# Optimization experiments

Measured on AMD Instinct MI355X. Metric: run time of the kernel, lower is better.

## Reference

```python
"""Hybrid bidirectional encoder trunk: two interleaved layers.

Layer i uses token mixer (i mod 2): 0 -> multi-head latent attention (MLA, low-rank
compressed q / kv with a decoupled shared rotary key), 1 -> grouped-query attention
(GQA) with per-head QK RMSNorm and 2-D axial rotary positions. In every layer the
active token mixer runs in parallel with a 4-head cross-attention head group into
256 memory tokens; both groups read ONE combined input projection and are merged by
concatenation into ONE output projection. Each layer then applies a dense SwiGLU FFN.
All attention is bidirectional (no masks).

Inputs:  x (BATCH, SEQ, D_MODEL) float32, mem (BATCH, 256, D_MODEL) float32, weights.
Output:  (BATCH, SEQ, D_MODEL)
"""
import jax, jax.numpy as jnp
from jax import lax

D_MODEL = 1024
BATCH = 8
SEQ = 8192
DEPTH = 2

GRID_W = 64
ROPE_THETA = 10000.0
Q_BLOCK = 128
EPS = 1e-6
N_MIXERS = 2

N_MEM = 256
MEM_HEADS = 4
MEM_HEAD_DIM = 128
MEM_W = MEM_HEADS * MEM_HEAD_DIM

MLA_HEADS = 8
MLA_Q_RANK = 384
MLA_KV_RANK = 256
MLA_NOPE = 128
MLA_ROPE = 64
MLA_V = 128
MLA_IN_W = MLA_Q_RANK + MLA_KV_RANK + MLA_ROPE

GQA_HEADS = 8
GQA_KV_HEADS = 2
GQA_HEAD_DIM = 128
GQA_Q_W = GQA_HEADS * GQA_HEAD_DIM
GQA_KV_W = GQA_KV_HEADS * GQA_HEAD_DIM
GQA_IN_W = GQA_Q_W + 2 * GQA_KV_W

MIX_W = MLA_HEADS * MLA_V + MEM_W

D_FF = -(-8 * D_MODEL // (3 * 256)) * 256


def _rmsnorm(x, g):
    x32 = x.astype(jnp.float32)
    y = x32 * lax.rsqrt(jnp.mean(x32 * x32, axis=-1, keepdims=True) + EPS)
    return (y * g.astype(jnp.float32)).astype(x.dtype)


def _axial_rope_tables(seq, dim, dtype):
    """cos/sin for 2-D axial rotary: first dim/2 dims -> row, last dim/2 -> column."""
    rows = seq // GRID_W
    row = jnp.repeat(jnp.arange(rows, dtype=jnp.float32), GRID_W)
    col = jnp.tile(jnp.arange(GRID_W, dtype=jnp.float32), rows)
    axis_dim = dim // 2
    inv = ROPE_THETA ** (-jnp.arange(0, axis_dim, 2, dtype=jnp.float32) / axis_dim)
    ang_r = row[:, None] * inv
    ang_c = col[:, None] * inv
    tabs = (jnp.cos(ang_r), jnp.sin(ang_r), jnp.cos(ang_c), jnp.sin(ang_c))
    return tuple(t[:, None, :].astype(dtype) for t in tabs)


def _rope_1d(x, cos, sin):
    x1, x2 = jnp.split(x, 2, axis=-1)
    return jnp.concatenate([x1 * cos - x2 * sin, x2 * cos + x1 * sin], axis=-1)


def _apply_axial_rope(x, tabs):
    cos_r, sin_r, cos_c, sin_c = tabs
    xr, xc = jnp.split(x, 2, axis=-1)
    return jnp.concatenate([_rope_1d(xr, cos_r, sin_r), _rope_1d(xc, cos_c, sin_c)], axis=-1)


def _blocked_attention(q_parts, k_parts, v, scale):
    """Bidirectional softmax attention swept over 128-query blocks.

    q_parts: list of (B,S,H,d_i); k_parts: list of (B,S,Hk,d_i) or (B,S,d_i) (shared over heads);
    v: (B,S,Hk,Dv); H = Hk * G, query head h uses kv head h // G. Returns (B,S,H,Dv).
    """
    B, S, Hk, Dv = v.shape
    H = q_parts[0].shape[2]
    G = H // Hk
    nb = S // Q_BLOCK
    qb = tuple(q.reshape(B, nb, Q_BLOCK, Hk, G, q.shape[-1]).transpose(1, 0, 2, 3, 4, 5)
               for q in q_parts)

    def one_block(qs):
        s = None
        for qp, kp in zip(qs, k_parts):
            eq = 'bqkgd,bskd->bkgqs' if kp.ndim == 4 else 'bqkgd,bsd->bkgqs'
            t = jnp.einsum(eq, qp, kp, preferred_element_type=jnp.float32)
            s = t if s is None else s + t
        p = jax.nn.softmax(s * scale, axis=-1).astype(v.dtype)
        return jnp.einsum('bkgqs,bskd->bqkgd', p, v)

    out = lax.map(one_block, qb)
    return out.transpose(1, 0, 2, 3, 4, 5).reshape(B, S, H, Dv)


def _mla_mixer(p, q_a_norm, w_q_b, kv_a_norm, w_kv_b, q_norm, k_norm, rope):
    B, S, _ = p.shape
    c_q = p[..., :MLA_Q_RANK]
    c_kv = p[..., MLA_Q_RANK:MLA_Q_RANK + MLA_KV_RANK]
    k_pe = p[..., MLA_Q_RANK + MLA_KV_RANK:]
    q = (_rmsnorm(c_q, q_a_norm) @ w_q_b).reshape(B, S, MLA_HEADS, MLA_NOPE + MLA_ROPE)
    kv = (_rmsnorm(c_kv, kv_a_norm) @ w_kv_b).reshape(B, S, MLA_HEADS, MLA_NOPE + MLA_V)
    q_nope = _rmsnorm(q[..., :MLA_NOPE], q_norm[:MLA_NOPE])
    q_pe = _apply_axial_rope(_rmsnorm(q[..., MLA_NOPE:], q_norm[MLA_NOPE:]), rope)
    k_nope = _rmsnorm(kv[..., :MLA_NOPE], k_norm[:MLA_NOPE])
    v = kv[..., MLA_NOPE:]
    k_pe = _apply_axial_rope(_rmsnorm(k_pe, k_norm[MLA_NOPE:])[:, :, None, :], rope)[:, :, 0, :]
    out = _blocked_attention([q_nope, q_pe], [k_nope, k_pe], v,
                             (MLA_NOPE + MLA_ROPE) ** -0.5)
    return out.reshape(B, S, MLA_HEADS * MLA_V)


def _gqa_mixer(p, q_norm, k_norm, rope):
    B, S, _ = p.shape
    q = p[..., :GQA_Q_W].reshape(B, S, GQA_HEADS, GQA_HEAD_DIM)
    k = p[..., GQA_Q_W:GQA_Q_W + GQA_KV_W].reshape(B, S, GQA_KV_HEADS, GQA_HEAD_DIM)
    v = p[..., GQA_Q_W + GQA_KV_W:].reshape(B, S, GQA_KV_HEADS, GQA_HEAD_DIM)
    q = _apply_axial_rope(_rmsnorm(q, q_norm), rope)
    k = _apply_axial_rope(_rmsnorm(k, k_norm), rope)
    out = _blocked_attention([q], [k], v, GQA_HEAD_DIM ** -0.5)
    return out.reshape(B, S, GQA_Q_W)


def _memory_attention(q, mem_n, w_kv, q_norm, k_norm):
    B, S, _ = q.shape
    M = mem_n.shape[1]
    q = _rmsnorm(q.reshape(B, S, MEM_HEADS, MEM_HEAD_DIM), q_norm)
    kv = (mem_n @ w_kv).reshape(B, M, 2, MEM_HEADS, MEM_HEAD_DIM)
    k = _rmsnorm(kv[:, :, 0], k_norm)
    v = kv[:, :, 1]
    s = jnp.einsum('bqhd,bmhd->bhqm', q, k, preferred_element_type=jnp.float32)
    p = jax.nn.softmax(s * (MEM_HEAD_DIM ** -0.5), axis=-1).astype(v.dtype)
    return jnp.einsum('bhqm,bmhd->bqhd', p, v).reshape(B, S, MEM_W)


def _swiglu(h, w_gate_up, w_down):
    gu = h @ w_gate_up
    g, u = gu[..., :D_FF], gu[..., D_FF:]
    return (jax.nn.silu(g) * u) @ w_down


def setup_inputs(seed: int = 0) -> dict:
    key = jax.random.key(seed)
    ks = iter(jax.random.split(key, 32))
    n_mla = (DEPTH + 1) // 2
    n_gqa = DEPTH // 2

    def w(shape, fan_in):
        return jax.random.normal(next(ks), shape, jnp.float32) * (fan_in ** -0.5)

    def gain(shape):
        return 1.0 + 0.05 * jax.random.normal(next(ks), shape, jnp.float32)

    return {
        "x": jax.random.normal(next(ks), (BATCH, SEQ, D_MODEL), jnp.float32),
        "mem": jax.random.normal(next(ks), (BATCH, N_MEM, D_MODEL), jnp.float32),
        "mem_norm": gain((D_MODEL,)),
        "norm_mix": gain((DEPTH, D_MODEL)),
        "norm_ffn": gain((DEPTH, D_MODEL)),
        "w_out": w((DEPTH, MIX_W, D_MODEL), MIX_W),
        "w_mem_kv": w((DEPTH, D_MODEL, 2 * MEM_W), D_MODEL),
        "memq_norm": gain((DEPTH, MEM_HEAD_DIM)),
        "memk_norm": gain((DEPTH, MEM_HEAD_DIM)),
        "w_gate_up": w((DEPTH, D_MODEL, 2 * D_FF), D_MODEL),
        "w_down": w((DEPTH, D_FF, D_MODEL), D_FF),
        "mla_w_in": w((n_mla, D_MODEL, MLA_IN_W + MEM_W), D_MODEL),
        "mla_q_a_norm": gain((n_mla, MLA_Q_RANK)),
        "mla_w_q_b": w((n_mla, MLA_Q_RANK, MLA_HEADS * (MLA_NOPE + MLA_ROPE)), MLA_Q_RANK),
        "mla_kv_a_norm": gain((n_mla, MLA_KV_RANK)),
        "mla_w_kv_b": w((n_mla, MLA_KV_RANK, MLA_HEADS * (MLA_NOPE + MLA_V)), MLA_KV_RANK),
        "mla_q_norm": gain((n_mla, MLA_NOPE + MLA_ROPE)),
        "mla_k_norm": gain((n_mla, MLA_NOPE + MLA_ROPE)),
        "gqa_w_in": w((n_gqa, D_MODEL, GQA_IN_W + MEM_W), D_MODEL),
        "gqa_q_norm": gain((n_gqa, GQA_HEAD_DIM)),
        "gqa_k_norm": gain((n_gqa, GQA_HEAD_DIM)),
    }


def reference(x, mem, mem_norm, norm_mix, norm_ffn, w_out, w_mem_kv, memq_norm, memk_norm,
              w_gate_up, w_down, mla_w_in, mla_q_a_norm, mla_w_q_b, mla_kv_a_norm, mla_w_kv_b,
              mla_q_norm, mla_k_norm, gqa_w_in, gqa_q_norm, gqa_k_norm):
    S = x.shape[1]
    rope_mla = _axial_rope_tables(S, MLA_ROPE, x.dtype)
    rope_gqa = _axial_rope_tables(S, GQA_HEAD_DIM, x.dtype)
    mem_n = _rmsnorm(mem, mem_norm)
    for i in range(DEPTH):
        j = i // N_MIXERS
        h = _rmsnorm(x, norm_mix[i])
        if i % N_MIXERS == 0:
            proj = h @ mla_w_in[j]
            mix = _mla_mixer(proj[..., :MLA_IN_W], mla_q_a_norm[j], mla_w_q_b[j],
                             mla_kv_a_norm[j], mla_w_kv_b[j], mla_q_norm[j], mla_k_norm[j],
                             rope_mla)
            q_mem = proj[..., MLA_IN_W:]
        else:
            proj = h @ gqa_w_in[j]
            mix = _gqa_mixer(proj[..., :GQA_IN_W], gqa_q_norm[j], gqa_k_norm[j], rope_gqa)
            q_mem = proj[..., GQA_IN_W:]
        mem_out = _memory_attention(q_mem, mem_n, w_mem_kv[i], memq_norm[i], memk_norm[i])
        x = x + jnp.concatenate([mix, mem_out], axis=-1) @ w_out[i]
        x = x + _swiglu(_rmsnorm(x, norm_ffn[i]), w_gate_up[i], w_down[i])
    return x
```

## Files before the change

kernel.hip:

```cpp
#include <hip/hip_runtime.h>
#include <hip/hip_cooperative_groups.h>
#include <cstdio>
#include <cstdint>
namespace cg = cooperative_groups;

#ifndef MK_ONE_LAUNCH
#define MK_ONE_LAUNCH 1
#endif

typedef unsigned short bf16_t;
typedef short bf16x8 __attribute__((ext_vector_type(8)));
typedef short s16x4 __attribute__((ext_vector_type(4)));
typedef float f32x4 __attribute__((ext_vector_type(4)));
typedef float f32x16 __attribute__((ext_vector_type(16)));
typedef unsigned u32x4 __attribute__((ext_vector_type(4)));
typedef unsigned u32x2 __attribute__((ext_vector_type(2)));
#define LAS __attribute__((address_space(3)))

constexpr int NTOK = 65536, SEQ = 8192, DM = 1024, DFF = 2816, NMEMROWS = 2048;
constexpr float EPS = 1e-6f;
constexpr float LOG2_THETA = 13.287712379549449f;
constexpr float INV2PI = 0.15915494309189535f;
constexpr size_t MiB = 1ull << 20;
constexpr size_t WS_WT_IN0 = 0;
constexpr size_t WS_WT_QB = WS_WT_IN0 + 1280ull * 1024 * 2;
constexpr size_t WS_WT_KVB = WS_WT_QB + 1536ull * 384 * 2;
constexpr size_t WS_WT_OUT = WS_WT_KVB + 2048ull * 256 * 2;
constexpr size_t WS_WT_MEMKV = WS_WT_OUT + 2ull * 1024 * 1536 * 2;
constexpr size_t WS_WT_GU = WS_WT_MEMKV + 2ull * 1024 * 1024 * 2;
constexpr size_t WS_WT_DN = WS_WT_GU + 2ull * 5632 * 1024 * 2;
constexpr size_t WS_WT_IN1 = WS_WT_DN + 2ull * 1024 * 2816 * 2;
constexpr size_t WS_WT_END = WS_WT_IN1 + 2048ull * 1024 * 2;
static_assert(WS_WT_END <= 56 * MiB, "weights region");
constexpr size_t WS_MEMN = 56 * MiB;
constexpr size_t WS_MEMKV = 60 * MiB;
constexpr size_t WS_HM = 72 * MiB;
constexpr size_t WS_R = 264 * MiB;
constexpr size_t WS_Q = WS_R + 160 * MiB;
constexpr size_t WS_KV = WS_Q + 192 * MiB;
constexpr size_t WS_END = WS_KV + 256 * MiB;

struct Params { const float* in[21]; float* out; unsigned char* ws; int ph_lo, ph_hi; };

__device__ __forceinline__ float bf2f(bf16_t v) { return __uint_as_float(((unsigned)v) << 16); }
__device__ __forceinline__ bf16_t f2bf(float f) { unsigned u = __float_as_uint(f); u += 0x7FFFu + ((u >> 16) & 1u); return (bf16_t)(u >> 16); }
__device__ __forceinline__ unsigned cvtpk(float lo, float hi) { unsigned r; asm volatile("v_cvt_pk_bf16_f32 %0, %1, %2" : "=v"(r) : "v"(lo), "v"(hi)); return r; }
__device__ __forceinline__ float wave_sum(float v) {
#pragma unroll
  for (int o = 32; o > 0; o >>= 1) v += __shfl_xor(v, o, 64);
  return v;
}

__device__ __forceinline__ int opaque_tid() { int t = threadIdx.x; asm volatile("" : "+v"(t)); return t; }

namespace pg8 {
constexpr int BM = 256, BK = 64, HALF = 128, HTB = HALF * BK * 2, STAGE_BYTES = 8 * HTB, NXCD = 8, WGM = 8;
__device__ __forceinline__ int lds_byte(int r, int c) { const int st = (r >> 4) * 2 + (c >> 5), rr = r & 15, cc = c & 31, ob = rr * 64 + cc * 2; return st * 1024 + (ob ^ (((ob >> 9) & 1) << 5)); }
__device__ __forceinline__ void stage_rc(int b, int& R, int& C) { const int st = b / 1024, sb = b % 1024, swz = sb ^ (((sb >> 9) & 1) << 5); R = (st >> 1) * 16 + swz / 64; C = (st & 1) * 32 + (swz % 64) / 2; }
__device__ __forceinline__ int perm32(int rho) { const int n = rho >> 4, i = rho & 15; return 8 * (i >> 2) + 4 * n + (i & 3); }
struct Unit { int pm, pn; };
struct Gemm { const bf16_t* A; const bf16_t* Bt; int M, N, K, lda; };
struct StaticOrder {
  int nM, nN, nwg, G, c;
  __device__ void init(int M, int N, int G_, int c_) { nM = M / BM; nN = N / BM; nwg = nM * nN; G = G_; c = c_; }
  __device__ bool next(int i, Unit& u) const {
    const long L = (long)i * G + c; if (L >= nwg) return false;
    int wgid = (int)L; { const int q = nwg / NXCD, r = nwg % NXCD, xcd = wgid % NXCD, off = wgid / NXCD; wgid = (xcd < r ? xcd * (q + 1) : r * (q + 1) + (xcd - r) * q) + off; }
    const int nig = WGM * nN, gid = wgid / nig, fm = gid * WGM, gsz = (nM - fm) < WGM ? (nM - fm) : WGM;
    u.pm = fm + ((wgid % nig) % gsz); u.pn = (wgid % nig) / gsz; return true;
  }
};

struct EpiBf16 {
  static constexpr bool PERM = true;
  bf16_t* O; int ldc;
  __device__ __forceinline__ void operator()(const f32x4 (&acc)[2][2][4][2], const Unit& u, int wr, int wc, int fr, int fq) const {
    const int row0 = u.pm * BM + wr * 64 + fr, col0 = u.pn * BM + wc * 32 + 8 * fq;
#pragma unroll
    for (int ai = 0; ai < 2; ++ai)
#pragma unroll
      for (int m = 0; m < 4; ++m) { bf16_t* rowp = O + (size_t)(row0 + ai * HALF + m * 16) * ldc + col0;
#pragma unroll
        for (int bj = 0; bj < 2; ++bj) { const f32x4 v0 = acc[ai][bj][m][0], v1 = acc[ai][bj][m][1];
          u32x4 w; w.x = cvtpk(v0[0], v0[1]); w.y = cvtpk(v0[2], v0[3]); w.z = cvtpk(v1[0], v1[1]); w.w = cvtpk(v1[2], v1[3]);
          *(u32x4*)(rowp + bj * HALF) = w; } }
  }
};
struct EpiResF32 {
  static constexpr bool PERM = false;
  float* out; const float* res;
  __device__ __forceinline__ void operator()(const f32x4 (&acc)[2][2][4][2], const Unit& u, int wr, int wc, int fr, int fq) const {
    const int row0 = u.pm * BM + wr * 64 + fr, col0 = u.pn * BM + wc * 32 + 4 * fq;
#pragma unroll
    for (int ai = 0; ai < 2; ++ai)
#pragma unroll
      for (int m = 0; m < 4; ++m) { const size_t off = (size_t)(row0 + ai * HALF + m * 16) * DM + col0;
#pragma unroll
        for (int bj = 0; bj < 2; ++bj)
#pragma unroll
          for (int n = 0; n < 2; ++n) { const f32x4 r = *(const f32x4*)(res + off + bj * HALF + n * 16); *(f32x4*)(out + off + bj * HALF + n * 16) = r + acc[ai][bj][m][n]; } }
  }
};
struct EpiSwiGLU {
  static constexpr bool PERM = true;
  bf16_t* O;
  __device__ __forceinline__ void operator()(const f32x4 (&acc)[2][2][4][2], const Unit& u, int wr, int wc, int fr, int fq) const {
    const int row0 = u.pm * BM + wr * 64 + fr, col0 = u.pn * HALF + wc * 32 + 8 * fq;
#pragma unroll
    for (int ai = 0; ai < 2; ++ai)
#pragma unroll
      for (int m = 0; m < 4; ++m) { bf16_t* rowp = O + (size_t)(row0 + ai * HALF + m * 16) * DFF + col0;
        float y[8];
#pragma unroll
        for (int n = 0; n < 2; ++n)
#pragma unroll
          for (int j = 0; j < 4; ++j) { const float g = acc[ai][0][m][n][j], up = acc[ai][1][m][n][j];
            const float e = __builtin_amdgcn_exp2f(-g * 1.4426950408889634f);
            y[n * 4 + j] = g * __builtin_amdgcn_rcpf(1.0f + e) * up; }
        u32x4 w; w.x = cvtpk(y[0], y[1]); w.y = cvtpk(y[2], y[3]); w.z = cvtpk(y[4], y[5]); w.w = cvtpk(y[6], y[7]);
        *(u32x4*)rowp = w; }
  }
};

template <class Epi>
__device__ __forceinline__ void gemm_phase(LAS unsigned char* lds, const Gemm g, const StaticOrder& S, const Epi& E) {
  const int tid = opaque_tid(), wid = __builtin_amdgcn_readfirstlane(tid >> 6), lane = tid & 63, wr = wid >> 2, wc = wid & 3, fr = lane & 15, fq = lane >> 4;
  const int K = g.K, nt = K / BK, lda = g.lda;
  unsigned voffA[2], voffB[2];
#pragma unroll
  for (int i = 0; i < 2; ++i) { int R, C; stage_rc(tid * 16 + i * 8192, R, C); const int Rb = Epi::PERM ? ((R & ~31) + perm32(R & 31)) : R;
    voffA[i] = (unsigned)(R * lda + C) * 2u; voffB[i] = (unsigned)(Rb * K + C) * 2u; }
  const size_t kstep = (size_t)(BK * 2);
  const size_t hstepA = (size_t)HALF * lda * 2, hstepB = (size_t)HALF * K * 2;
  const size_t tstepA = 2 * hstepA, tstepB = 2 * hstepB;
  const unsigned ldsw = (unsigned)wid * 1024u;
  const int aoff = lds_byte(wr * 64 + fr, fq * 8), boff = lds_byte(wc * 32 + fr, fq * 8);
#define PG8_SA(b, h) (((b) * 2 + (h)) * HTB)
#define PG8_SB(b, h) ((4 + (b) * 2 + (h)) * HTB)
#define PG8_STAGE(bufoff, gbase, voff) do { _Pragma("unroll") for (int _i = 0; _i < 2; ++_i) \
    __builtin_amdgcn_global_load_lds((const unsigned*)((const char*)(gbase) + (voff)[_i]), (LAS unsigned*)(lds + (bufoff) + ldsw + _i * 8192), 16, 0, 0); } while (0)
#define PG8_LDA(dst, b, h) do { _Pragma("unroll") for (int m = 0; m < 4; ++m) _Pragma("unroll") for (int k = 0; k < 2; ++k) dst[m][k] = *(const LAS bf16x8*)(lds + PG8_SA(b, h) + aoff + m * 2048 + k * 1024); } while (0)
#define PG8_LDB(dst, b, h) do { _Pragma("unroll") for (int n = 0; n < 2; ++n) _Pragma("unroll") for (int k = 0; k < 2; ++k) dst[n][k] = *(const LAS bf16x8*)(lds + PG8_SB(b, h) + boff + n * 2048 + k * 1024); } while (0)
#define PG8_MMA(ai, bj, At, Bt) do { __builtin_amdgcn_s_setprio(1); _Pragma("unroll") for (int m = 0; m < 4; ++m) _Pragma("unroll") for (int n = 0; n < 2; ++n) _Pragma("unroll") for (int k = 0; k < 2; ++k) \
    acc[ai][bj][m][n] = __builtin_amdgcn_mfma_f32_16x16x32_bf16(Bt[n][k], At[m][k], acc[ai][bj][m][n], 0, 0, 0); __builtin_amdgcn_s_setprio(0); } while (0)
#define PG8_WAIT_V(n) asm volatile("s_waitcnt vmcnt(" #n ")" ::: "memory")
#define PG8_WAIT_L(n) asm volatile("s_waitcnt lgkmcnt(" #n ")" ::: "memory")
#define PG8_BAR __builtin_amdgcn_s_barrier()
#define PG8_SCHED __builtin_amdgcn_sched_barrier(0)
  Unit cur, nxt; int ui = 0;
  if (!S.next(0, cur)) return;
  f32x4 acc[2][2][4][2];
#pragma unroll
  for (int a = 0; a < 2; ++a)
#pragma unroll
    for (int b = 0; b < 2; ++b)
#pragma unroll
      for (int m = 0; m < 4; ++m)
#pragma unroll
        for (int n = 0; n < 2; ++n) acc[a][b][m][n] = (f32x4){0.f, 0.f, 0.f, 0.f};
  bf16x8 At[4][2], B0[2][2], B1[2][2];
  const char* cA = (const char*)g.A + (size_t)cur.pm * tstepA; const char* cB = (const char*)g.Bt + (size_t)cur.pn * tstepB;
  PG8_STAGE(PG8_SB(0, 0), cB, voffB); PG8_STAGE(PG8_SA(0, 0), cA, voffA); PG8_STAGE(PG8_SB(0, 1), cB + hstepB, voffB); PG8_STAGE(PG8_SA(0, 1), cA + hstepA, voffA);
  if (wr == 1) PG8_BAR;
  PG8_WAIT_V(4); PG8_BAR;
  PG8_STAGE(PG8_SB(1, 0), cB + kstep, voffB); PG8_STAGE(PG8_SA(1, 0), cA + kstep, voffA); PG8_STAGE(PG8_SB(1, 1), cB + hstepB + kstep, voffB);
  PG8_WAIT_V(6); PG8_BAR;
  for (;;) {
    const bool has_next = S.next(ui + 1, nxt);
    const char* nA = has_next ? (const char*)g.A + (size_t)nxt.pm * tstepA : cA; const char* nB = has_next ? (const char*)g.Bt + (size_t)nxt.pn * tstepB : cB;
    for (int t = 0; t < nt; t += 2) {
      const bool last = (t == nt - 2);
      const char* a1 = cA + (size_t)(t + 1) * kstep;
      const char* a2 = last ? nA : cA + (size_t)(t + 2) * kstep; const char* b2 = last ? nB : cB + (size_t)(t + 2) * kstep;
      const char* a3 = a2 + kstep; const char* b3 = b2 + kstep;
      PG8_LDB(B0, 0, 0); PG8_SCHED; PG8_LDA(At, 0, 0); PG8_STAGE(PG8_SA(1, 1), a1 + hstepA, voffA);
      PG8_WAIT_L(8); PG8_BAR; PG8_WAIT_L(0); PG8_MMA(0, 0, At, B0); PG8_BAR; PG8_SCHED;
      PG8_LDB(B1, 0, 1); PG8_STAGE(PG8_SB(0, 0), b2, voffB);
      PG8_BAR; PG8_WAIT_L(0); PG8_MMA(0, 1, At, B1); PG8_BAR;
      PG8_LDA(At, 0, 1); PG8_STAGE(PG8_SA(0, 0), a2, voffA);
      PG8_BAR; PG8_WAIT_L(0); PG8_MMA(1, 0, At, B0); PG8_BAR; PG8_SCHED;
      PG8_STAGE(PG8_SB(0, 1), b2 + hstepB, voffB);
      PG8_WAIT_V(6); PG8_BAR; PG8_MMA(1, 1, At, B1); PG8_BAR;
      PG8_LDB(B0, 1, 0); PG8_SCHED; PG8_LDA(At, 1, 0); PG8_STAGE(PG8_SA(0, 1), a2 + hstepA, voffA);
      PG8_WAIT_L(8); PG8_BAR; PG8_WAIT_L(0); PG8_MMA(0, 0, At, B0); PG8_BAR; PG8_SCHED;
      PG8_LDB(B1, 1, 1); PG8_STAGE(PG8_SB(1, 0), b3, voffB);
      PG8_BAR; PG8_WAIT_L(0); PG8_MMA(0, 1, At, B1); PG8_BAR;
      PG8_LDA(At, 1, 1); PG8_STAGE(PG8_SA(1, 0), a3, voffA);
      PG8_BAR; PG8_WAIT_L(0); PG8_MMA(1, 0, At, B0); PG8_BAR; PG8_SCHED;
// ... 164 lines not shown
  constexpr int SE = 0, SO = SDEPTH - 1;
  SLOAD(SE, 0); asm volatile("s_waitcnt vmcnt(0)" ::: "memory"); SWRITE(0, SE); __syncthreads();
  qkt<DQK>(pA0, pA1, K_lds, K2_lds, qr, q2l, r32, hi); partialSM(pA0, pA1, m_reg, mnA, alA, C, thr_s);
  SLOAD(SO, KVBLK); if constexpr (SDEPTH == 2) { if (2 < NT) SLOAD(SE, 2 * KVBLK); }
  SWAIT(); SWRITE(1, SO); __syncthreads();
  for (int j = 1; j + 1 < NT; j += 2) {
    SBAR(); qkt<DQK>(pB0, pB1, K_lds + SHM_K, K2_lds + SHM_K2, qr, q2l, r32, hi);
    finishSM(pA0, pA1, alA, l_reg, pa0, pa1, pa2, pa3); SBAR();
    SLOAD(SO, (j + SDEPTH) * KVBLK); SBAR();
    pv_d0(o, vb0, pa0, pa1, pa2, pa3); partialSM(pB0, pB1, m_reg, mnB, alB, C, thr_s);
    __syncthreads(); SWAIT(); SWRITE(0, SE);
    RESC(alB); __syncthreads();
    SBAR(); qkt<DQK>(pA0, pA1, K_lds, K2_lds, qr, q2l, r32, hi);
    finishSM(pB0, pB1, alB, l_reg, pa0, pa1, pa2, pa3); SBAR();
    if (SDEPTH == 1 || j + 3 < NT) SLOAD(SE, (j + 1 + SDEPTH) * KVBLK); SBAR();
    pv_d0(o, vb0 + SHM_V, pa0, pa1, pa2, pa3); partialSM(pA0, pA1, m_reg, mnA, alA, C, thr_s);
    __syncthreads(); SWAIT(); SWRITE(1, SO);
    RESC(alA); __syncthreads();
  }
  SBAR(); qkt<DQK>(pB0, pB1, K_lds + SHM_K, K2_lds + SHM_K2, qr, q2l, r32, hi);
  finishSM(pA0, pA1, alA, l_reg, pa0, pa1, pa2, pa3); SBAR();
  pv_d0(o, vb0, pa0, pa1, pa2, pa3); partialSM(pB0, pB1, m_reg, mnB, alB, C, thr_s);
  __syncthreads(); RESC(alB);
  finishSM(pB0, pB1, alB, l_reg, pa0, pa1, pa2, pa3); SBAR();
  pv_d0(o, vb0 + SHM_V, pa0, pa1, pa2, pa3);
  if (hi == 0) li_l[r32] = l_reg; asm volatile("s_waitcnt lgkmcnt(0)" ::: "memory");
  float rli[16];
#pragma unroll
  for (int r = 0; r < 16; ++r) rli[r] = __builtin_amdgcn_rcpf(li_l[crow(r, hi)]);
  bf16_t* Ow = Ob + (long)(wid * QBLK) * ldo;
#pragma unroll
  for (int r = 0; r < 16; ++r) { int orow = crow(r, hi);
#pragma unroll
    for (int d0 = 0; d0 < 4; ++d0) Ow[(long)orow * ldo + d0 * 32 + r32] = f2bf(o[d0][r] * rli[r]); }
#undef SLOAD
#undef SWRITE
#undef SWAIT
#undef RESC
}
struct AttnJob { const bf16_t* Q; const bf16_t* Q2; int ldq, qhs; const bf16_t* K; int ldk, khs; long kbs; const bf16_t* K2; int ldk2; const bf16_t* V; int ldv; bf16_t* O; int H, gshift, seq, nunits; float scale; };
template <int DQK, int SDEPTH>
__device__ __forceinline__ void run_attn(const AttnJob& a, char* lds) {
  for (int u = blockIdx.x; u < a.nunits; u += gridDim.x) {
    const int per_b = a.H * 32, b = u / per_b, rest = u - b * per_b, h = rest % a.H, qb = rest / a.H, kh = h >> a.gshift;
    const long tok0 = (long)b * SEQ + qb * 256;
    attn_body<DQK, SDEPTH>(a.Q + tok0 * a.ldq + h * a.qhs, a.Q2 + tok0 * a.ldq + h * 64, a.ldq, a.K + (long)b * a.kbs + kh * a.khs, a.ldk, a.K2 + (long)b * SEQ * a.ldk2, a.ldk2,
                           a.V + (long)b * a.kbs + kh * a.khs, a.ldv, a.O + tok0 * 1536 + h * 128, 1536, a.seq, a.scale, lds);
  }
}
}

__device__ __forceinline__ void rms_rows(const float* __restrict__ src, const float* __restrict__ gain, bf16_t* __restrict__ dst, int nrows) {
  const int tid_ = opaque_tid(), wid = tid_ >> 6, lane = tid_ & 63;
  for (int row = blockIdx.x * 8 + wid; row < nrows; row += gridDim.x * 8) {
    const f32x4* s = (const f32x4*)(src + (size_t)row * DM);
    f32x4 v[4]; float ss = 0.f;
#pragma unroll
    for (int j = 0; j < 4; ++j) { v[j] = s[lane + 64 * j]; ss += v[j][0] * v[j][0] + v[j][1] * v[j][1] + v[j][2] * v[j][2] + v[j][3] * v[j][3]; }
    ss = wave_sum(ss);
    const float rs = rsqrtf(ss * (1.f / DM) + EPS);
#pragma unroll
    for (int j = 0; j < 4; ++j) { const f32x4 g = ((const f32x4*)gain)[lane + 64 * j];
      u32x2 w; w.x = cvtpk(v[j][0] * rs * g[0], v[j][1] * rs * g[1]); w.y = cvtpk(v[j][2] * rs * g[2], v[j][3] * rs * g[3]);
      *(u32x2*)(dst + (size_t)row * DM + (lane + 64 * j) * 4) = w; }
  }
}
template <int MODE>
__device__ __forceinline__ void prep_w(const float* __restrict__ src, int K, int Nsrc, bf16_t* __restrict__ dst, int Ndst, const float* __restrict__ kgain) {
  const long total = (long)Ndst * (K / 8);
  for (long i = (long)blockIdx.x * 512 + opaque_tid(); i < total; i += (long)gridDim.x * 512) {
    const int n = (int)(i % Ndst), k8 = (int)(i / Ndst);
    int ns = n;
    if (MODE == 1) { const int pn = n >> 8, r = n & 255, bj = r >> 7, ii = r & 127; ns = bj * DFF + pn * 128 + ii; }
    if (MODE == 2) { ns = n < 640 ? n : (n < 1152 ? n + 64 : (n < 1216 ? n - 512 : Nsrc)); }
    if (MODE == 3) { ns = n < 1024 ? (n >> 7) * 192 + (n & 127) : ((n - 1024) >> 6) * 192 + 128 + ((n - 1024) & 63); }
    float x[8];
#pragma unroll
    for (int j = 0; j < 8; ++j) x[j] = (ns < Nsrc) ? src[(size_t)(k8 * 8 + j) * Nsrc + ns] : 0.f;
    if (kgain) {
#pragma unroll
      for (int j = 0; j < 8; ++j) x[j] *= kgain[k8 * 8 + j];
    }
    u32x4 w; w.x = cvtpk(x[0], x[1]); w.y = cvtpk(x[2], x[3]); w.z = cvtpk(x[4], x[5]); w.w = cvtpk(x[6], x[7]);
    *(u32x4*)(dst + (size_t)n * K + k8 * 8) = w;
  }
}
__device__ __forceinline__ void unpack8(u32x4 w, float* v) {
#pragma unroll
  for (int i = 0; i < 4; ++i) { v[2 * i] = __uint_as_float(w[i] << 16); v[2 * i + 1] = __uint_as_float(w[i] & 0xffff0000u); }
}
__device__ __forceinline__ u32x4 pack8(const float* v) { u32x4 w; w.x = cvtpk(v[0], v[1]); w.y = cvtpk(v[2], v[3]); w.z = cvtpk(v[4], v[5]); w.w = cvtpk(v[6], v[7]); return w; }
__device__ __forceinline__ float sumsq8(const float* v) { float s = 0.f;
#pragma unroll
  for (int j = 0; j < 8; ++j) s += v[j] * v[j];
  return s; }
template <int GL> __device__ __forceinline__ float group_sum(float s) {
#pragma unroll
  for (int o = 1; o < GL; o <<= 1) s += __shfl_xor(s, o, 64);
  return s;
}
__device__ __forceinline__ void load8(float* g, const float* __restrict__ p) { const f32x4 a = *(const f32x4*)p, b = *(const f32x4*)(p + 4);
  g[0] = a[0]; g[1] = a[1]; g[2] = a[2]; g[3] = a[3]; g[4] = b[0]; g[5] = b[1]; g[6] = b[2]; g[7] = b[3]; }
template <int GL> __device__ __forceinline__ void norm8(float* v, const float* g) {
  const float ss = group_sum<GL>(sumsq8(v)); const float rs = rsqrtf(ss * (1.f / (GL * 8)) + EPS);
#pragma unroll
  for (int j = 0; j < 8; ++j) v[j] *= rs * g[j];
}
template <int XM> __device__ __forceinline__ void rope8(float* v, const float* inv, float pos, bool first) {
#pragma unroll
  for (int j = 0; j < 8; ++j) {
    const float partner = __shfl_xor(v[j], XM, 64);
    float rev = pos * inv[j] * INV2PI; rev -= floorf(rev);
    const float c = __builtin_amdgcn_cosf(rev), s = __builtin_amdgcn_sinf(rev);
    v[j] = first ? v[j] * c - partner * s : v[j] * c + partner * s;
  }
}
template <int NE> __device__ __forceinline__ void ld_seg(float* v, const bf16_t* p, int lane) {
#pragma unroll
  for (int j = 0; j < NE; ++j) v[j] = bf2f(p[lane + 64 * j]);
}
template <int NE> __device__ __forceinline__ void st_seg(const float* v, bf16_t* p, int lane) {
#pragma unroll
  for (int j = 0; j < NE; ++j) p[lane + 64 * j] = f2bf(v[j]);
}
template <int NE, int ROPE> __device__ __forceinline__ void norm_seg(float* v, const float* __restrict__ gain, int lane, int prow, int pcol) {
  float ss = 0.f;
#pragma unroll
  for (int j = 0; j < NE; ++j) ss += v[j] * v[j];
  ss = wave_sum(ss);
  const float rs = rsqrtf(ss * (1.f / (64 * NE)) + EPS);
#pragma unroll
  for (int j = 0; j < NE; ++j) v[j] = v[j] * rs * gain[lane + 64 * j];
  if constexpr (ROPE && NE == 2) {
    const int f = lane & 31; const float inv = exp2f(-(float)(2 * f) * (1.f / 64.f) * LOG2_THETA);
#pragma unroll
    for (int j = 0; j < 2; ++j) {
      const float partner = __shfl_xor(v[j], 32, 64);
      const float ang = (float)(j == 0 ? prow : pcol) * inv;
      float rev = ang * INV2PI; rev -= floorf(rev);
      const float c = __builtin_amdgcn_cosf(rev), s = __builtin_amdgcn_sinf(rev);
      v[j] = (lane < 32) ? v[j] * c - partner * s : v[j] * c + partner * s;
    }
  }
  if constexpr (ROPE && NE == 1) {
    const int f = lane & 15; const float inv = exp2f(-(float)(2 * f) * (1.f / 32.f) * LOG2_THETA);
    const float partner = __shfl_xor(v[0], 16, 64);
    const float ang = (float)(lane < 32 ? prow : pcol) * inv;
    float rev = ang * INV2PI; rev -= floorf(rev);
    const float c = __builtin_amdgcn_cosf(rev), s = __builtin_amdgcn_sinf(rev);
    v[0] = (lane & 16) ? v[0] * c + partner * s : v[0] * c - partner * s;
  }
}

constexpr int LDS_BYTES = pg8::STAGE_BYTES;
static_assert(att::SHM_ATTN <= LDS_BYTES, "lds");
constexpr int NPHASE = 18;
#ifndef PHMASK
#define PHMASK 0xf
#endif
#ifndef REPMASK
#define REPMASK 0
#endif
#ifndef A128_SD
#define A128_SD 1
#endif
#ifndef KARG
#define KARG 0
#endif
#define wt_in0 ((bf16_t*)(p.ws + WS_WT_IN0))
#define wt_qb ((bf16_t*)(p.ws + WS_WT_QB))
#define wt_kvb ((bf16_t*)(p.ws + WS_WT_KVB))
#define wt_out ((bf16_t*)(p.ws + WS_WT_OUT))
#define wt_memkv ((bf16_t*)(p.ws + WS_WT_MEMKV))
#define wt_gu ((bf16_t*)(p.ws + WS_WT_GU))
#define wt_dn ((bf16_t*)(p.ws + WS_WT_DN))
#define wt_in1 ((bf16_t*)(p.ws + WS_WT_IN1))
#define memn ((bf16_t*)(p.ws + WS_MEMN))
#define memkv ((bf16_t*)(p.ws + WS_MEMKV))
#define hbuf ((bf16_t*)(p.ws + WS_HM))
#define mix ((bf16_t*)(p.ws + WS_HM))
#define proj ((bf16_t*)(p.ws + WS_R))
#define act ((bf16_t*)(p.ws + WS_R))
#define qbuf ((bf16_t*)(p.ws + WS_Q))
#define kvbuf ((bf16_t*)(p.ws + WS_KV))

struct GemmJob { const bf16_t* A; int lda; const bf16_t* Bt; int M, N, K; int kind; bf16_t* O; int ldc; const float* res; int coff; };

__device__ __forceinline__ int gemm_jobs(const Params& p, int ph, int gi, GemmJob& j) {
  const float* x = p.in[0];
  j.M = NTOK; j.res = nullptr; j.coff = 0; j.O = nullptr; j.ldc = 0;
  switch (ph) {
  case 1:
    if (gi == 0) { j.A = hbuf; j.lda = 1024; j.Bt = wt_in0; j.N = 1280; j.K = 1024; j.kind = 0; j.O = proj; j.ldc = 1280; }
    else { j.A = memn; j.lda = 1024; j.Bt = wt_memkv + (size_t)(gi - 1) * 1024 * 1024; j.M = NMEMROWS; j.N = 1024; j.K = 1024; j.kind = 0; j.O = memkv + (size_t)(gi - 1) * NMEMROWS * 1024; j.ldc = 1024; j.coff = (gi - 1) * 128; }
    return 3;
  case 3:
    if (gi == 0) { j.A = proj; j.lda = 1280; j.Bt = wt_qb; j.N = 1536; j.K = 384; j.kind = 0; j.O = qbuf; j.ldc = 1536; }
    else { j.A = proj + 384; j.lda = 1280; j.Bt = wt_kvb; j.N = 2048; j.K = 256; j.kind = 0; j.O = kvbuf; j.ldc = 2048; }
    return 2;
  case 6: case 14: { const int L = ph == 6 ? 0 : 1;
    j.A = mix; j.lda = 1536; j.Bt = wt_out + (size_t)L * 1024 * 1536; j.N = 1024; j.K = 1536; j.kind = 1; j.res = L == 0 ? x : p.out; return 1; }
  case 8: case 16: { const int L = ph == 8 ? 0 : 1;
    j.A = hbuf; j.lda = 1024; j.Bt = wt_gu + (size_t)L * 5632 * 1024; j.N = 5632; j.K = 1024; j.kind = 2; j.O = act; return 1; }
  case 9: case 17: { const int L = ph == 9 ? 0 : 1;
    j.A = act; j.lda = DFF; j.Bt = wt_dn + (size_t)L * 1024 * 2816; j.N = 1024; j.K = DFF; j.kind = 1; j.res = p.out; return 1; }
  case 11:
    j.A = hbuf; j.lda = 1024; j.Bt = wt_in1; j.N = 2048; j.K = 1024; j.kind = 0; j.O = proj; j.ldc = 2048; return 1;
  default: return 0;
  }
}

__global__ __launch_bounds__(512) void mega(Params p_) {
  extern __shared__ __attribute__((aligned(16))) unsigned char shm[];
  LAS unsigned char* glds = (LAS unsigned char*)shm;
  char* alds = (char*)shm;
  const Params* pp = (const Params*)__builtin_amdgcn_kernarg_segment_ptr();
  const int ph_lo = p_.ph_lo, ph_hi = p_.ph_hi;

  for (int ph = ph_lo; ph < ph_hi; ++ph) {
    if (ph == 2) continue;
#if KARG
    asm volatile("" : "+s"(pp));
    const Params& p = *pp;
#else
    const Params& p = p_;
#endif
    const float* x = p.in[0];
    for (int rep = 0; rep < 1 + ((REPMASK >> ph) & 1); ++rep) {
    const int tid_ = opaque_tid(), wid = tid_ >> 6, lane = tid_ & 63;
    const int gw = blockIdx.x * 8 + wid, nw = gridDim.x * 8;
    if (PHMASK & 1) switch (ph) {
    case 0: {
      prep_w<2>(p.in[11], 1024, 1216, wt_in0, 1280, nullptr);
      prep_w<3>(p.in[13], 384, 1536, wt_qb, 1536, p.in[12]);
      prep_w<0>(p.in[15], 256, 2048, wt_kvb, 2048, p.in[14]);
      for (int i = 0; i < 2; ++i) {
        prep_w<0>(p.in[5] + (size_t)i * 1536 * 1024, 1536, 1024, wt_out + (size_t)i * 1024 * 1536, 1024, nullptr);
        prep_w<0>(p.in[6] + (size_t)i * 1024 * 1024, 1024, 1024, wt_memkv + (size_t)i * 1024 * 1024, 1024, nullptr);
        prep_w<1>(p.in[9] + (size_t)i * 1024 * 5632, 1024, 5632, wt_gu + (size_t)i * 5632 * 1024, 5632, nullptr);
        prep_w<0>(p.in[10] + (size_t)i * 2816 * 1024, 2816, 1024, wt_dn + (size_t)i * 1024 * 2816, 1024, nullptr);
      }
      prep_w<0>(p.in[18], 1024, 2048, wt_in1, 2048, nullptr);
      rms_rows(p.in[1], p.in[2], memn, NMEMROWS);
      rms_rows(x, p.in[3], hbuf, NTOK);
    } break;
    case 4: {
      const int l16 = lane & 15, l8 = lane & 7;
      float inv64[8], g_mq[8], g_qn[8], g_qp[8], g_kn[8], g_kp[8];
#pragma unroll
      for (int j = 0; j < 8; ++j) inv64[j] = exp2f(-(float)(2 * ((l8 & 1) * 8 + j)) * (1.f / 32.f) * LOG2_THETA);
      load8(g_mq, p.in[7] + l16 * 8); load8(g_qn, p.in[16] + l16 * 8); load8(g_qp, p.in[16] + 128 + l8 * 8); load8(g_kn, p.in[17] + l16 * 8); load8(g_kp, p.in[17] + 128 + l8 * 8);
      const bool first64 = !(l8 & 2);
      for (int t = gw; t < NTOK; t += nw) {
        const int sq = t & (SEQ - 1); const float pos64 = (float)((l8 < 4) ? (sq >> 6) : (sq & 63));
        bf16_t* pr = proj + (size_t)t * 1280 + lane * 8; bf16_t* qrow = qbuf + (size_t)t * 1536 + lane * 8; bf16_t* kvrow = kvbuf + (size_t)t * 2048 + lane * 8;
        const u32x4 P0 = *(const u32x4*)pr, P1 = *(const u32x4*)(pr + 512);
        u32x4 P2 = {0u, 0u, 0u, 0u}; if (lane < 32) P2 = *(const u32x4*)(pr + 1024);
        const u32x4 Q0 = *(const u32x4*)qrow, Q1 = *(const u32x4*)(qrow + 512), Q2 = *(const u32x4*)(qrow + 1024);
        const u32x4 KV0 = *(const u32x4*)kvrow, KV1 = *(const u32x4*)(kvrow + 512), KV2 = *(const u32x4*)(kvrow + 1024), KV3 = *(const u32x4*)(kvrow + 1536);
        float a[8], b[8];
        unpack8(P0, a); unpack8(P1, b);
        const float s0 = sumsq8(a), s1 = sumsq8(b);
        const float ssq = wave_sum(lane < 48 ? s0 : 0.f), sskv = wave_sum((lane >= 48 ? s0 : 0.f) + (lane < 16 ? s1 : 0.f));
        const float rs_q = rsqrtf(ssq * (1.f / 384.f) + EPS), rs_kv = rsqrtf(sskv * (1.f / 256.f) + EPS);
        norm8<16>(b, g_mq); if (lane >= 16) *(u32x4*)(pr + 512) = pack8(b);
        unpack8(P2, a);
        { const float s8 = group_sum<8>(sumsq8(a)), s16 = s8 + __shfl_xor(s8, 8, 64);
          const float rsA = rsqrtf(s16 * (1.f / 128.f) + EPS), rsB = rsqrtf(s8 * (1.f / 64.f) + EPS);
#pragma unroll
          for (int j = 0; j < 8; ++j) { b[j] = a[j] * rsB * g_kp[j]; a[j] = a[j] * rsA * g_mq[j]; }
          rope8<2>(b, inv64, pos64, first64);
#pragma unroll
          for (int j = 0; j < 8; ++j) a[j] = lane < 16 ? a[j] : b[j];
          if (lane < 24) *(u32x4*)(pr + 1024) = pack8(a); }
        unpack8(Q0, a);
#pragma unroll
        for (int j = 0; j < 8; ++j) a[j] *= rs_q;
        norm8<16>(a, g_qn); *(u32x4*)qrow = pack8(a);
        unpack8(Q1, a);
#pragma unroll
        for (int j = 0; j < 8; ++j) a[j] *= rs_q;
        norm8<16>(a, g_qn); *(u32x4*)(qrow + 512) = pack8(a);
        unpack8(Q2, a);
#pragma unroll
        for (int j = 0; j < 8; ++j) a[j] *= rs_q;
        norm8<8>(a, g_qp); rope8<2>(a, inv64, pos64, first64); *(u32x4*)(qrow + 1024) = pack8(a);
        const bool is_k = !((lane >> 4) & 1);
#define KVCHUNK(W, OFF) do { unpack8(W, a); _Pragma("unroll") for (int j = 0; j < 8; ++j) { a[j] *= rs_kv; b[j] = a[j]; } norm8<16>(b, g_kn); \
          _Pragma("unroll") for (int j = 0; j < 8; ++j) a[j] = is_k ? b[j] : a[j]; *(u32x4*)(kvrow + (OFF)) = pack8(a); } while (0)
        KVCHUNK(KV0, 0); KVCHUNK(KV1, 512); KVCHUNK(KV2, 1024); KVCHUNK(KV3, 1536);
#undef KVCHUNK
      }
      for (int r = gw; r < 2 * NMEMROWS; r += nw) {
        float g_mk[8]; load8(g_mk, p.in[8] + (r / NMEMROWS) * 128 + l16 * 8);
        bf16_t* row = memkv + (size_t)r * 1024 + lane * 8;
        float a[8]; unpack8(*(const u32x4*)row, a); norm8<16>(a, g_mk); *(u32x4*)row = pack8(a);
      }
    } break;
    case 7: case 15: rms_rows(p.out, p.in[4] + (ph == 7 ? 0 : 1024), hbuf, NTOK); break;
    case 10: rms_rows(p.out, p.in[3] + 1024, hbuf, NTOK); break;
    case 12: {
      const int l16 = lane & 15;
      float inv128[8], g_q[8], g_k[8], g_mq[8];
#pragma unroll
      for (int j = 0; j < 8; ++j) inv128[j] = exp2f(-(float)(2 * ((l16 & 3) * 8 + j)) * (1.f / 64.f) * LOG2_THETA);
      load8(g_q, p.in[19] + l16 * 8); load8(g_k, p.in[20] + l16 * 8); load8(g_mq, p.in[7] + 128 + l16 * 8);
      const bool first128 = !(l16 & 4);
      for (int t = gw; t < NTOK; t += nw) {
        const int sq = t & (SEQ - 1); const float pos128 = (float)((l16 < 8) ? (sq >> 6) : (sq & 63));
        bf16_t* row = proj + (size_t)t * 2048 + lane * 8;
        const u32x4 W0 = *(const u32x4*)row, W1 = *(const u32x4*)(row + 512), W2 = *(const u32x4*)(row + 1024), W3 = *(const u32x4*)(row + 1536);
        float a[8];
        unpack8(W0, a); norm8<16>(a, g_q); rope8<4>(a, inv128, pos128, first128); *(u32x4*)row = pack8(a);
        unpack8(W1, a); norm8<16>(a, g_q); rope8<4>(a, inv128, pos128, first128); *(u32x4*)(row + 512) = pack8(a);
        unpack8(W2, a); norm8<16>(a, g_k); rope8<4>(a, inv128, pos128, first128); if (lane < 32) *(u32x4*)(row + 1024) = pack8(a);
        unpack8(W3, a); norm8<16>(a, g_mq); *(u32x4*)(row + 1536) = pack8(a);
      }
    } break;
    default: break;
    }
    if (PHMASK & 2) {
      GemmJob j; const int ng = gemm_jobs(p, ph, 0, j);
      for (int gi = 0; gi < ng; ++gi) {
        if (gi) gemm_jobs(p, ph, gi, j);
        if (j.kind == 0) pg8::run_gemm(glds, j.A, j.lda, j.Bt, j.M, j.N, j.K, pg8::EpiBf16{j.O, j.ldc}, j.coff);
        else if (j.kind == 1) pg8::run_gemm(glds, j.A, j.lda, j.Bt, j.M, j.N, j.K, pg8::EpiResF32{p.out, j.res}, j.coff);
        else pg8::run_gemm(glds, j.A, j.lda, j.Bt, j.M, j.N, j.K, pg8::EpiSwiGLU{j.O}, j.coff);
      }
    }
    if ((PHMASK & 12) && (ph == 5 || ph == 13)) {
      const int L = ph == 5 ? 0 : 1;
      att::AttnJob a;
      if (L == 0) {
        a.Q = qbuf; a.Q2 = qbuf + 1024; a.ldq = 1536; a.qhs = 128; a.K = kvbuf; a.ldk = 2048; a.khs = 256; a.kbs = (long)SEQ * 2048; a.K2 = proj + 1152; a.ldk2 = 1280;
        a.V = kvbuf + 128; a.ldv = 2048; a.O = mix; a.H = 8; a.gshift = 0; a.seq = SEQ; a.nunits = 2048; a.scale = 0.072168783648703220f;
        if (PHMASK & 4) att::run_attn<192, 1>(a, alds);
      } else {
        a.Q = proj; a.Q2 = proj; a.ldq = 2048; a.qhs = 128; a.K = proj + 1024; a.ldk = 2048; a.khs = 128; a.kbs = (long)SEQ * 2048; a.K2 = proj; a.ldk2 = 0;
        a.V = proj + 1280; a.ldv = 2048; a.O = mix; a.H = 8; a.gshift = 2; a.seq = SEQ; a.nunits = 2048; a.scale = 0.088388347648318440f;
      }
      for (int pass = (L == 0 ? 1 : 0); pass < 2; ++pass) {
        if (pass == 1) {
          a.Q = L == 0 ? proj + 640 : proj + 1536; a.Q2 = a.Q; a.ldq = L == 0 ? 1280 : 2048; a.qhs = 128;
          a.K = memkv + (size_t)L * NMEMROWS * 1024; a.ldk = 1024; a.khs = 128; a.kbs = 256 * 1024; a.K2 = a.K; a.ldk2 = 0;
          a.V = a.K + 512; a.ldv = 1024; a.O = mix + 1024; a.H = 4; a.gshift = 0; a.seq = 256; a.nunits = 1024; a.scale = 0.088388347648318440f;
        }
        if (PHMASK & 8) att::run_attn<128, A128_SD>(a, alds);
      }
    }
    }
    if (ph + 1 < ph_hi) cg::this_grid().sync();
  }
}

extern "C" void kernel_launch(void* const* d_in, const int* in_sizes, int n_in, void* d_out, int out_size, void* d_ws, size_t ws_size, hipStream_t stream) {
  static int grid = 0;
  if (grid == 0) {
    if (n_in != 21 || in_sizes[0] != NTOK * DM || out_size != NTOK * DM || ws_size < WS_END) {
      fprintf(stderr, "kernel_launch: shape/workspace mismatch (n_in %d, in0 %d, out %d, ws %zu, need %zu)\n", n_in, n_in > 0 ? in_sizes[0] : -1, out_size, ws_size, (size_t)WS_END);
      grid = -1; return; }
    int dev = 0, cus = 0, per_cu = 0;
    (void)hipGetDevice(&dev); (void)hipDeviceGetAttribute(&cus, hipDeviceAttributeMultiprocessorCount, dev);
    if (hipFuncSetAttribute((const void*)mega, hipFuncAttributeMaxDynamicSharedMemorySize, LDS_BYTES) != hipSuccess) { fprintf(stderr, "kernel_launch: hipFuncSetAttribute failed\n"); grid = -1; return; }
    if (hipOccupancyMaxActiveBlocksPerMultiprocessor(&per_cu, (const void*)mega, 512, LDS_BYTES) != hipSuccess || per_cu < 1) { fprintf(stderr, "kernel_launch: occupancy query says %d\n", per_cu); per_cu = 1; }
    (void)hipGetLastError();
    grid = cus * 1;
    if (grid <= 0) grid = 256;
  }
  if (grid < 0) return;
  Params p{};
  for (int i = 0; i < 21; ++i) p.in[i] = (const float*)d_in[i];
  p.out = (float*)d_out; p.ws = (unsigned char*)d_ws;
#if MK_ONE_LAUNCH
  p.ph_lo = 0; p.ph_hi = NPHASE;
  void* args[] = {&p};
  hipError_t e = hipLaunchCooperativeKernel((const void*)mega, dim3(grid), dim3(512), args, LDS_BYTES, stream);
  if (e != hipSuccess) fprintf(stderr, "kernel_launch: cooperative launch failed: %s (grid %d)\n", hipGetErrorString(e), grid);
#else
  for (int ph = 0; ph < NPHASE; ++ph) {
    p.ph_lo = ph; p.ph_hi = ph + 1;
    hipLaunchKernelGGL(mega, dim3(grid), dim3(512), LDS_BYTES, stream, p);
  }
#endif
}
```

Baseline: 10.26 ms.

## Replace cooperative grid sync with hierarchical per-XCD atomic barrier

Replaces cg::this_grid().sync() between the 17 phase boundaries with a custom two-level barrier. Blocks first arrive on a per-XCD counter, and one leader per XCD then arrives on a top-level counter, which reduces cross-die atomic traffic. Block counts per XCD are found at runtime from arrival counters and cached in LDS. A memset before each launch clears the barrier words. The cost is added complexity, a spin timeout escape path, and reliance on correct release/acquire fences for correctness.

```diff
diff --git a/kernel.hip b/kernel.hip
--- a/kernel.hip
+++ b/kernel.hip
@@ -34,6 +34,7 @@
 static_assert(WS_WT_END <= 56 * MiB, "weights region");
 constexpr size_t WS_MEMN = 56 * MiB;
 constexpr size_t WS_MEMKV = 60 * MiB;
+constexpr size_t WS_BAR = 70 * MiB;
 constexpr size_t WS_HM = 72 * MiB;
 constexpr size_t WS_R = 264 * MiB;
 constexpr size_t WS_Q = WS_R + 160 * MiB;
@@ -504,8 +505,70 @@
   }
 }
 
-constexpr int LDS_BYTES = pg8::STAGE_BYTES;
-static_assert(att::SHM_ATTN <= LDS_BYTES, "lds");
+#define XB_TMO      128
+#define XB_XCNT(j)  (256  + 64 * (j))
+#define XB_XSUB(j)  (1280 + 64 * (j))
+#define XB_XGEN(j)  (2304 + 64 * (j))
+#define XB_TOP      3328
+#define XB_TOPGEN   3392
+#define XCD_BAR_WORDS 3456
+#define XB_SPIN_CAP (1u << 22)
+__device__ __forceinline__ unsigned xb_ld(unsigned* p)              { return __hip_atomic_load(p, __ATOMIC_RELAXED, __HIP_MEMORY_SCOPE_AGENT); }
+__device__ __forceinline__ unsigned xb_add(unsigned* p, unsigned v) { return __hip_atomic_fetch_add(p, v, __ATOMIC_RELAXED, __HIP_MEMORY_SCOPE_AGENT); }
+__device__ __forceinline__ unsigned xb_xcc_id() { return (unsigned)__builtin_amdgcn_s_getreg((3 << 11) | 20) & 0xFu; }
+#define XB_SPIN(cond, bar) do { unsigned _sp = 0; while (cond) { __builtin_amdgcn_s_sleep(1); \
+    if ((++_sp & 255u) == 0u) { if (xb_ld(&(bar)[XB_TMO])) break; if (_sp > XB_SPIN_CAP) { atomicAdd(&(bar)[XB_TMO], 1u); break; } } } } while (0)
+struct XcdBarrier { unsigned* bar; unsigned x; volatile LAS unsigned* st; };
+__device__ __forceinline__ XcdBarrier xcd_barrier_post(unsigned* bar, volatile LAS unsigned* st) {
+  XcdBarrier b; b.bar = bar; b.x = xb_xcc_id(); b.st = st;
+  if (threadIdx.x == 0) (void)xb_add(&bar[XB_XCNT(b.x)], 1u);
+  return b;
+}
+__device__ __forceinline__ void xcd_barrier_complete(unsigned* bar, unsigned x, unsigned& nloc, unsigned& nx) {
+  const unsigned G = gridDim.x * gridDim.y * gridDim.z;
+  unsigned sum, cnt, mine, sp = 0u;
+  for (;;) {
+    sum = 0u; cnt = 0u; mine = 0u;
+#pragma unroll
+    for (unsigned j = 0; j < 16; ++j) { const unsigned c = xb_ld(&bar[XB_XCNT(j)]); sum += c; cnt += (c > 0u) ? 1u : 0u; mine = (j == x) ? c : mine; }
+    if (sum == G) break;
+    __builtin_amdgcn_s_sleep(1);
+    if ((++sp & 255u) == 0u) { if (xb_ld(&bar[XB_TMO])) break; if (sp > XB_SPIN_CAP) { atomicAdd(&bar[XB_TMO], 1u); break; } }
+  }
+  nloc = mine > 0u ? mine : 1u; nx = cnt > 0u ? cnt : 1u;
+}
+__device__ __forceinline__ void xcd_barrier(const XcdBarrier& b) {
+  asm volatile("s_waitcnt vmcnt(0)" ::: "memory");
+  __syncthreads();
+  if (threadIdx.x == 0) {
+    unsigned* bar = b.bar;
+    __builtin_amdgcn_s_waitcnt(0);
+    unsigned nloc = b.st[0], nx = b.st[1];
+    if (nloc == 0u) { xcd_barrier_complete(bar, b.x, nloc, nx); b.st[0] = nloc; b.st[1] = nx; }
+    const unsigned old = xb_add(&bar[XB_XSUB(b.x)], 1u);
+    const unsigned gen = old / nloc;
+    if (old + 1u == (gen + 1u) * nloc) {
+      __builtin_amdgcn_fence(__ATOMIC_RELEASE, "agent");
+      asm volatile("s_waitcnt vmcnt(0)" ::: "memory");
+      const unsigned og = xb_add(&bar[XB_TOP], 1u);
+      const unsigned tg = og / nx;
+      if (og + 1u == (tg + 1u) * nx) xb_add(&bar[XB_TOPGEN], 1u);
+      else XB_SPIN(xb_ld(&bar[XB_TOPGEN]) == tg, bar);
+      __builtin_amdgcn_fence(__ATOMIC_ACQUIRE, "agent");
+      xb_add(&bar[XB_XGEN(b.x)], 1u);
+      asm volatile("s_waitcnt vmcnt(0)" ::: "memory");
+    } else {
+      XB_SPIN(xb_ld(&bar[XB_XGEN(b.x)]) == gen, bar);
+      __builtin_amdgcn_fence(__ATOMIC_ACQUIRE, "agent");
+      asm volatile("s_waitcnt vmcnt(0)" ::: "memory");
+    }
+  }
+  __syncthreads();
+}
+
+constexpr int LDS_MAIN = pg8::STAGE_BYTES;
+constexpr int LDS_BYTES = LDS_MAIN + 16;
+static_assert(att::SHM_ATTN <= LDS_MAIN, "lds");
 constexpr int NPHASE = 18;
 #ifndef PHMASK
 #define PHMASK 0xf
@@ -568,6 +631,11 @@
   char* alds = (char*)shm;
   const Params* pp = (const Params*)__builtin_amdgcn_kernarg_segment_ptr();
   const int ph_lo = p_.ph_lo, ph_hi = p_.ph_hi;
+  volatile LAS unsigned* bst = (volatile LAS unsigned*)(glds + LDS_MAIN);
+  if (threadIdx.x == 0) { bst[0] = 0u; bst[1] = 0u; }
+  __syncthreads();
+  const XcdBarrier xb = xcd_barrier_post((unsigned*)(p_.ws + WS_BAR), bst);
+  if (ph_lo < 0) cg::this_grid().sync();
 
   for (int ph = ph_lo; ph < ph_hi; ++ph) {
     if (ph == 2) continue;
@@ -701,7 +769,7 @@
       }
     }
     }
-    if (ph + 1 < ph_hi) cg::this_grid().sync();
+    if (ph + 1 < ph_hi) xcd_barrier(xb);
   }
 }
 
@@ -720,6 +788,7 @@
     if (grid <= 0) grid = 256;
   }
   if (grid < 0) return;
+  if (hipMemsetAsync((char*)d_ws + WS_BAR, 0, XCD_BAR_WORDS * 4, stream) != hipSuccess) { fprintf(stderr, "kernel_launch: memset of barrier words failed\n"); return; }
   Params p{};
   for (int i = 0; i < 21; ++i) p.in[i] = (const float*)d_in[i];
   p.out = (float*)d_out; p.ws = (unsigned char*)d_ws;
```

Result: no change. 10.10 ms (-1.5%).
